# Performance work log

Hardware: AMD Instinct MI355X
Metric: run time of the kernel (lower is better)

## Reference

```python
import jax, jax.numpy as jnp
from jax import lax

D_MODEL = 1024
BATCH = 16
SEQ = 4096
DEPTH = 4

GRID_W = 64
CTX_LEN = 256
N_MIXERS = 2
N_GLA_LAYERS = (DEPTH + 1) // 2
N_MLA_LAYERS = DEPTH // 2
EPS = 1e-6

GLA_HEADS = 4
GLA_DK = D_MODEL // 2 // GLA_HEADS
GLA_DV = D_MODEL // GLA_HEADS
GLA_GATE_RANK = 16
GLA_GATE_NORMALIZER = 16.0
GLA_CHUNK = 64
GLA_IN = 2 * GLA_HEADS * GLA_DK + 2 * GLA_HEADS * GLA_DV

MLA_HEADS = 8
MLA_NOPE = 128
MLA_ROPE = 64
MLA_QK = MLA_NOPE + MLA_ROPE
MLA_V = 128
MLA_Q_RANK = 384
MLA_KV_RANK = 256
MLA_DOWN = MLA_Q_RANK + MLA_KV_RANK + MLA_ROPE
ROPE_THETA = 10000.0
ROPE_FREQS = MLA_ROPE // 4
Q_BLOCK = 128

D_FF = 2816
CONV_W = 3


def rmsnorm(x, g):
    xf = x.astype(jnp.float32)
    y = xf * lax.rsqrt(jnp.mean(xf * xf, axis=-1, keepdims=True) + EPS)
    return (y * g.astype(jnp.float32)).astype(x.dtype)


def ada_modulation(cond, w, b):
    m = jax.nn.silu(cond) @ w + b
    return jnp.split(m, 6, axis=-1)


def modulate(x, g, shift, scale):
    return rmsnorm(x, g) * (1 + scale[..., None, :]) + shift[..., None, :]


def axial_rope_tables(length):
    rows = length // GRID_W
    t = jnp.arange(rows * GRID_W)
    row = (t // GRID_W).astype(jnp.float32)
    col = (t % GRID_W).astype(jnp.float32)
    inv = ROPE_THETA ** (-jnp.arange(ROPE_FREQS, dtype=jnp.float32) / ROPE_FREQS)
    ang = jnp.stack([row[:, None] * inv, col[:, None] * inv], axis=1)
    return jnp.cos(ang)[:, None], jnp.sin(ang)[:, None]


def apply_axial_rope(x, cos, sin):
    xr = x.astype(jnp.float32).reshape(*x.shape[:-1], 2, 2, ROPE_FREQS)
    x1, x2 = xr[..., 0, :], xr[..., 1, :]
    out = jnp.stack([x1 * cos - x2 * sin, x1 * sin + x2 * cos], axis=-2)
    return out.reshape(x.shape).astype(x.dtype)


def gla_project(h, w_in):
    B, L, _ = h.shape
    q, k, v, r = jnp.split(h @ w_in, [GLA_HEADS * GLA_DK, 2 * GLA_HEADS * GLA_DK,
                                      2 * GLA_HEADS * GLA_DK + GLA_HEADS * GLA_DV], axis=-1)
    q = q.reshape(B, L, GLA_HEADS, GLA_DK) * (GLA_DK ** -0.5)
    k = k.reshape(B, L, GLA_HEADS, GLA_DK)
    v = v.reshape(B, L, GLA_HEADS, GLA_DV)
    return q, k, v, r


def gla_log_decay(h, w1, w2, b):
    z = ((h @ w1) @ w2 + b).astype(jnp.float32)
    return (jax.nn.log_sigmoid(z) / GLA_GATE_NORMALIZER).reshape(*h.shape[:-1], GLA_HEADS, GLA_DK)


def gla_chunked(q, k, v, g, s0):
    B, L, H, _ = q.shape
    n = L // GLA_CHUNK
    def chunks(a):
        return a.reshape(B, n, GLA_CHUNK, H, a.shape[-1]).astype(jnp.float32)
    qc, kc, vc, gc = chunks(q), chunks(k), chunks(v), chunks(g)
    b = jnp.cumsum(gc, axis=2)
    b_last = b[:, :, -1:]
    q_dec = qc * jnp.exp(b)
    k_intra = kc * jnp.exp(-b)
    k_state = kc * jnp.exp(b_last - b)
    mask = jnp.tril(jnp.ones((GLA_CHUNK, GLA_CHUNK), dtype=bool))
    scores = jnp.where(mask, jnp.einsum('bnthd,bnshd->bnhts', q_dec, k_intra), 0.0)
    o_intra = jnp.einsum('bnhts,bnshv->bnthv', scores, vc)

    def step(S, xs):
        qd, ks, vv, bl = xs
        o = jnp.einsum('bthd,bhdv->bthv', qd, S)
        S = S * jnp.exp(bl)[..., None] + jnp.einsum('bthd,bthv->bhdv', ks, vv)
        return S, o

    xs = (jnp.moveaxis(q_dec, 1, 0), jnp.moveaxis(k_state, 1, 0),
          jnp.moveaxis(vc, 1, 0), jnp.moveaxis(b_last[:, :, 0], 1, 0))
    s_final, o_inter = lax.scan(step, s0.astype(jnp.float32), xs)
    o = o_intra + jnp.moveaxis(o_inter, 0, 1)
    return o.reshape(B, L, H, v.shape[-1]).astype(v.dtype), s_final


def gla_bidirectional(q, k, v, g_fwd, g_bwd, s_fwd0, s_bwd0):
    o_f, s_f = gla_chunked(q, k, v, g_fwd, s_fwd0)
    flip = lambda a: jnp.flip(a, axis=1)
    o_b, s_b = gla_chunked(flip(q), flip(k), flip(v), flip(g_bwd), s_bwd0)
    return o_f + flip(o_b), s_f, s_b


def gla_output(o, r, out_norm, w_out):
    B, L = o.shape[:2]
    o = rmsnorm(o, out_norm).reshape(B, L, GLA_HEADS * GLA_DV)
    return (o * jax.nn.silu(r)) @ w_out


def gla_mixer(h, hc, w_in, gate_w1, gate_w2, gate_b, out_norm, w_out, need_ctx_out):
    B = h.shape[0]
    s0 = jnp.zeros((B, GLA_HEADS, GLA_DK, GLA_DV), jnp.float32)
    qc, kc, vc, rc = gla_project(hc, w_in)
    gfc = gla_log_decay(hc, gate_w1[0], gate_w2[0], gate_b[0])
    gbc = gla_log_decay(hc, gate_w1[1], gate_w2[1], gate_b[1])
    oc, s_fwd, s_bwd = gla_bidirectional(qc, kc, vc, gfc, gbc, s0, s0)
    q, k, v, r = gla_project(h, w_in)
    gf = gla_log_decay(h, gate_w1[0], gate_w2[0], gate_b[0])
    gb = gla_log_decay(h, gate_w1[1], gate_w2[1], gate_b[1])
    o, _, _ = gla_bidirectional(q, k, v, gf, gb, s_fwd, s_bwd)
    out = gla_output(o, r, out_norm, w_out)
    out_c = gla_output(oc, rc, out_norm, w_out) if need_ctx_out else None
    return out, out_c


def split_norm(t, g):
    return jnp.concatenate([rmsnorm(t[..., :MLA_NOPE], g[:MLA_NOPE]),
                            rmsnorm(t[..., MLA_NOPE:], g[MLA_NOPE:])], axis=-1)


def mla_qkv(h, w_down, q_lora_norm, kv_lora_norm, w_uq, w_ukv, q_norm, k_norm, rope, want_q):
    B, L, _ = h.shape
    c_q, c_kv, k_pe = jnp.split(h @ w_down, [MLA_Q_RANK, MLA_Q_RANK + MLA_KV_RANK], axis=-1)
    kv = (rmsnorm(c_kv, kv_lora_norm) @ w_ukv).reshape(B, L, MLA_HEADS, MLA_NOPE + MLA_V)
    k_nope, v = kv[..., :MLA_NOPE], kv[..., MLA_NOPE:]
    k_nope = rmsnorm(k_nope, k_norm[:MLA_NOPE])
    k_pe = rmsnorm(k_pe, k_norm[MLA_NOPE:])[:, :, None, :]
    if rope is not None:
        k_pe = apply_axial_rope(k_pe, *rope)
    k = jnp.concatenate([k_nope, jnp.broadcast_to(k_pe, (B, L, MLA_HEADS, MLA_ROPE))], axis=-1)
    q = None
    if want_q:
        q = split_norm((rmsnorm(c_q, q_lora_norm) @ w_uq).reshape(B, L, MLA_HEADS, MLA_QK), q_norm)
        if rope is not None:
            q = jnp.concatenate([q[..., :MLA_NOPE], apply_axial_rope(q[..., MLA_NOPE:], *rope)], axis=-1)
    return q, k, v


def block_softmax_attention(q, k, v):
    B, L, H, Dh = q.shape
    nb = L // Q_BLOCK
    scale = Dh ** -0.5
    qb = jnp.moveaxis(q.reshape(B, nb, Q_BLOCK, H, Dh), 1, 0)
    def one(qblk):
        s = jnp.einsum('bqhd,bkhd->bhqk', qblk, k).astype(jnp.float32) * scale
        p = jax.nn.softmax(s, axis=-1).astype(v.dtype)
        return jnp.einsum('bhqk,bkhv->bqhv', p, v)
    o = lax.map(one, qb)
    return jnp.moveaxis(o, 0, 1).reshape(B, L, H, v.shape[-1])


def mla_mixer(h, hc, w_down, q_lora_norm, kv_lora_norm, w_uq, w_ukv, q_norm, k_norm, w_out, rope, need_ctx_out):
    B, L, _ = h.shape
    qc, kc, vc = mla_qkv(hc, w_down, q_lora_norm, kv_lora_norm, w_uq, w_ukv, q_norm, k_norm, None, need_ctx_out)
    q, k, v = mla_qkv(h, w_down, q_lora_norm, kv_lora_norm, w_uq, w_ukv, q_norm, k_norm, rope, True)
    o = block_softmax_attention(q, jnp.concatenate([kc, k], axis=1), jnp.concatenate([vc, v], axis=1))
    out = o.reshape(B, L, MLA_HEADS * MLA_V) @ w_out
    out_c = None
    if need_ctx_out:
        oc = block_softmax_attention(qc, kc, vc)
        out_c = oc.reshape(B, hc.shape[1], MLA_HEADS * MLA_V) @ w_out
    return out, out_c


def depthwise_conv3(u, w, b):
    up = jnp.pad(u, ((0, 0), (1, 1), (0, 0)))
    return up[:, :-2] * w[0] + up[:, 1:-1] * w[1] + up[:, 2:] * w[2] + b


def conv_ffn(h, w_up, conv_w, conv_b, w_down):
    u = depthwise_conv3(h @ w_up, conv_w, conv_b)
    a, g = jnp.split(u, 2, axis=-1)
    return (jax.nn.silu(g) * a) @ w_down


def setup_inputs(seed: int = 0) -> dict:
    key = jax.random.key(seed)
    ks = jax.random.split(key, 32)
    nrm = lambda k, shape, s: jax.random.normal(k, shape, jnp.float32) * s
    gain = lambda k, shape: 1.0 + 0.05 * jax.random.normal(k, shape, jnp.float32)
    return {
        'x': nrm(ks[0], (BATCH, SEQ, D_MODEL), 1.0),
        'c': nrm(ks[1], (BATCH, D_MODEL), 1.0),
        'ctx': nrm(ks[2], (BATCH, CTX_LEN, D_MODEL), 1.0),
        'c_ctx': nrm(ks[3], (D_MODEL,), 1.0),
        'w_ada': nrm(ks[4], (DEPTH, D_MODEL, 6 * D_MODEL), 0.5 * D_MODEL ** -0.5),
        'b_ada': nrm(ks[5], (DEPTH, 6 * D_MODEL), 0.02),
        'norm_mix': gain(ks[6], (DEPTH, D_MODEL)),
        'norm_ffn': gain(ks[7], (DEPTH, D_MODEL)),
        'gla_w_in': nrm(ks[8], (N_GLA_LAYERS, D_MODEL, GLA_IN), D_MODEL ** -0.5),
        'gla_gate_w1': nrm(ks[9], (N_GLA_LAYERS, 2, D_MODEL, GLA_GATE_RANK), D_MODEL ** -0.5),
        'gla_gate_w2': nrm(ks[10], (N_GLA_LAYERS, 2, GLA_GATE_RANK, GLA_HEADS * GLA_DK), GLA_GATE_RANK ** -0.5),
        'gla_gate_b': nrm(ks[11], (N_GLA_LAYERS, 2, GLA_HEADS * GLA_DK), 0.1),
        'gla_out_norm': gain(ks[12], (N_GLA_LAYERS, GLA_DV)),
        'gla_w_out': nrm(ks[13], (N_GLA_LAYERS, GLA_HEADS * GLA_DV, D_MODEL), (GLA_HEADS * GLA_DV) ** -0.5),
        'mla_w_down': nrm(ks[14], (N_MLA_LAYERS, D_MODEL, MLA_DOWN), D_MODEL ** -0.5),
        'mla_q_lora_norm': gain(ks[15], (N_MLA_LAYERS, MLA_Q_RANK)),
        'mla_kv_lora_norm': gain(ks[16], (N_MLA_LAYERS, MLA_KV_RANK)),
        'mla_w_uq': nrm(ks[17], (N_MLA_LAYERS, MLA_Q_RANK, MLA_HEADS * MLA_QK), MLA_Q_RANK ** -0.5),
        'mla_w_ukv': nrm(ks[18], (N_MLA_LAYERS, MLA_KV_RANK, MLA_HEADS * (MLA_NOPE + MLA_V)), MLA_KV_RANK ** -0.5),
        'mla_q_norm': gain(ks[19], (N_MLA_LAYERS, MLA_QK)),
        'mla_k_norm': gain(ks[20], (N_MLA_LAYERS, MLA_QK)),
        'mla_w_out': nrm(ks[21], (N_MLA_LAYERS, MLA_HEADS * MLA_V, D_MODEL), (MLA_HEADS * MLA_V) ** -0.5),
        'ffn_w_up': nrm(ks[22], (DEPTH, D_MODEL, 2 * D_FF), D_MODEL ** -0.5),
        'ffn_conv_w': nrm(ks[23], (DEPTH, CONV_W, 2 * D_FF), CONV_W ** -0.5),
        'ffn_conv_b': nrm(ks[24], (DEPTH, 2 * D_FF), 0.02),
        'ffn_w_down': nrm(ks[25], (DEPTH, D_FF, D_MODEL), D_FF ** -0.5),
    }


def reference(x, c, ctx, c_ctx, w_ada, b_ada, norm_mix, norm_ffn,
              gla_w_in, gla_gate_w1, gla_gate_w2, gla_gate_b, gla_out_norm, gla_w_out,
              mla_w_down, mla_q_lora_norm, mla_kv_lora_norm, mla_w_uq, mla_w_ukv,
              mla_q_norm, mla_k_norm, mla_w_out,
              ffn_w_up, ffn_conv_w, ffn_conv_b, ffn_w_down):
    rope = axial_rope_tables(x.shape[1])
    xc = ctx
    for i in range(DEPTH):
        last = i == DEPTH - 1
        j = i // N_MIXERS
        sh1, sc1, g1, sh2, sc2, g2 = ada_modulation(c, w_ada[i], b_ada[i])
        csh1, csc1, cg1, csh2, csc2, cg2 = ada_modulation(c_ctx, w_ada[i], b_ada[i])
# ... rest of the reference not shown
```

## Files before the change

kernel.hip:

```cpp
#include <hip/hip_runtime.h>
#include <hip/hip_cooperative_groups.h>
#include <cstdio>
#include <cstdint>
namespace cg = cooperative_groups;

#ifndef MK_MULTI
#define MK_MULTI 0
#endif

#define LAS __attribute__((address_space(3)))
#define DI __device__ __forceinline__
typedef unsigned short bf16_t;
typedef short bf16x8 __attribute__((ext_vector_type(8)));
typedef short s16x4 __attribute__((ext_vector_type(4)));
typedef float f32x2 __attribute__((ext_vector_type(2)));
typedef float f32x4 __attribute__((ext_vector_type(4)));
typedef float f32x16 __attribute__((ext_vector_type(16)));
typedef unsigned u32x2 __attribute__((ext_vector_type(2)));
typedef unsigned u32x4 __attribute__((ext_vector_type(4)));

constexpr int DM = 1024, NB = 16, SEQ = 4096, CTXL = 256;
constexpr int TL = NB * SEQ, TC = NB * CTXL, MR = TL + TC;
constexpr int KEYS = CTXL + SEQ;
constexpr int DFF = 2816, DFFH = 1408;
// ... 134 lines not shown
        E.template prefetch<KIND>(pre, cur, wr, wc, fr, fq, ui & 1);
        for (int t = 0; t < nt; t += 2) {
            const bool last = (t == nt - 2);
            const char* a1 = cA + (size_t)(t + 1) * kstep;
            const char* a2 = last ? nA : cA + (size_t)(t + 2) * kstep; const char* b2 = last ? nB : cB + (size_t)(t + 2) * kstep;
            const char* a3 = a2 + kstep; const char* b3 = b2 + kstep;
            PG8_LDB(B0, 0, 0); PG8_SCHED; PG8_LDA(At, 0, 0); PG8_STAGE(PG8_SA(1, 1), a1 + hstepA, voffA);
            PG8_WAIT_L(8); PG8_BAR; PG8_WAIT_L(0); PG8_MMA(0, 0, At, B0); PG8_BAR; PG8_SCHED;
            PG8_LDB(B1, 0, 1); PG8_STAGE(PG8_SB(0, 0), b2, voffB);
            PG8_BAR; PG8_WAIT_L(0); PG8_MMA(0, 1, At, B1); PG8_BAR;
            PG8_LDA(At, 0, 1); PG8_STAGE(PG8_SA(0, 0), a2, voffA);
            PG8_BAR; PG8_WAIT_L(0); PG8_MMA(1, 0, At, B0); PG8_BAR; PG8_SCHED;
            PG8_STAGE(PG8_SB(0, 1), b2 + hstepB, voffB);
            PG8_WAIT_V(6); PG8_BAR; PG8_MMA(1, 1, At, B1); PG8_BAR;
            PG8_LDB(B0, 1, 0); PG8_SCHED; PG8_LDA(At, 1, 0); PG8_STAGE(PG8_SA(0, 1), a2 + hstepA, voffA);
            PG8_WAIT_L(8); PG8_BAR; PG8_WAIT_L(0); PG8_MMA(0, 0, At, B0); PG8_BAR; PG8_SCHED;
            PG8_LDB(B1, 1, 1); PG8_STAGE(PG8_SB(1, 0), b3, voffB);
            PG8_BAR; PG8_WAIT_L(0); PG8_MMA(0, 1, At, B1); PG8_BAR;
            PG8_LDA(At, 1, 1); PG8_STAGE(PG8_SA(1, 0), a3, voffA);
            PG8_BAR; PG8_WAIT_L(0); PG8_MMA(1, 0, At, B0); PG8_BAR; PG8_SCHED;
            PG8_STAGE(PG8_SB(1, 1), b3 + hstepB, voffB);
            PG8_WAIT_V(6); PG8_BAR; PG8_MMA(1, 1, At, B1); PG8_BAR;
        }
        E.template run<KIND>(acc, pre, cur, wr, wc, fr, fq, ui & 1);
        if (!has_next) break;
#pragma unroll
        for (int a = 0; a < 2; ++a)
#pragma unroll
            for (int b = 0; b < 2; ++b)
#pragma unroll
                for (int m = 0; m < 4; ++m)
#pragma unroll
                    for (int n = 0; n < 2; ++n) acc[a][b][m][n] = (f32x4){0.f, 0.f, 0.f, 0.f};
        cur = nxt; cA = nA; cB = nB; ++ui;
    }
    PG8_WAIT_V(0);
    if (wr == 0) PG8_BAR;
    PG8_BAR;
#undef PG8_SA
#undef PG8_SB
#undef PG8_STAGE
#undef PG8_LDA
#undef PG8_LDB
#undef PG8_MMA
#undef PG8_WAIT_V
#undef PG8_WAIT_L
#undef PG8_BAR
// ... 71 lines not shown
#define OP_G(dst, v) dst = SILU2(v)
#define OP_A(dst, v) dst *= v
#define CONV_W(BJ, Q) const LAS float* wp_ = wbuf + (BJ) * 640 + cl + 2 * (Q); \
            const f32x2 w0 = *(const LAS f32x2*)wp_, w1 = *(const LAS f32x2*)(wp_ + 128), w2 = *(const LAS f32x2*)(wp_ + 256), bb = *(const LAS f32x2*)(wp_ + 384), sw = *(const LAS f32x2*)(wp_ + 512);
        { CONV_W(1, 0) CONV_GROUP(1, 0, 0, OP_G); CONV_GROUP(1, 0, 1, OP_G); }
        { CONV_W(1, 1) CONV_GROUP(1, 1, 0, OP_G); CONV_GROUP(1, 1, 1, OP_G); }
        { CONV_W(1, 2) CONV_GROUP(1, 2, 0, OP_G); CONV_GROUP(1, 2, 1, OP_G); }
        { CONV_W(1, 3) CONV_GROUP(1, 3, 0, OP_G); CONV_GROUP(1, 3, 1, OP_G); }
        { CONV_W(0, 0) CONV_GROUP(0, 0, 0, OP_A); CONV_GROUP(0, 0, 1, OP_A); }
        { CONV_W(0, 1) CONV_GROUP(0, 1, 0, OP_A); CONV_GROUP(0, 1, 1, OP_A); }
        { CONV_W(0, 2) CONV_GROUP(0, 2, 0, OP_A); CONV_GROUP(0, 2, 1, OP_A); }
        { CONV_W(0, 3) CONV_GROUP(0, 3, 0, OP_A); CONV_GROUP(0, 3, 1, OP_A); }
#undef CONV_W
#undef CONV_GROUP
#undef OP_G
#undef OP_A
#undef SILU2
#undef H2
#define ST16(AI, MM) do { u32x4 w_; w_.x = cvt_pk_bf16(sg[AI][MM][0][0], sg[AI][MM][0][1]); w_.y = cvt_pk_bf16(sg[AI][MM][1][0], sg[AI][MM][1][1]); w_.z = cvt_pk_bf16(sg[AI][MM][2][0], sg[AI][MM][2][1]); w_.w = cvt_pk_bf16(sg[AI][MM][3][0], sg[AI][MM][3][1]); \
            *(u32x4*)(O + (size_t)(rowt + (AI) * 128 + (MM) * 16) * 2816 + u.pn * 128 + cl) = w_; } while (0)
        ST16(0, 0); ST16(0, 1); ST16(0, 2); ST16(0, 3); ST16(1, 0); ST16(1, 1); ST16(1, 2); ST16(1, 3);
#undef ST16
    }
    template <int K> static constexpr bool perm_of() { return K != EPI_RESID; }
    template <int kind> DI void prefetch(Pre& P, const pg8::Unit& u, int wr, int wc, int fr, int fq, int par) const {
        (void)P;
        if constexpr (kind == EPI_GLA_IN || kind == EPI_BF16 || kind == EPI_FFN_UP) {
            const float* rsb = (const float*)(kind == EPI_FFN_UP ? q4 : q3);
            if (rsb) {
                LAS float* pw = xch + PREW_F + (wr * 4 + wc) * 192;
                const int bidx = u.pm < 256 ? (u.pm >> 4) : 16;
                if (fq == 0) {
                    const float* rsp = rsb + u.pm * 256 + wr * 64 + fr;
#pragma unroll
                    for (int g = 0; g < 8; ++g) __builtin_amdgcn_global_load_lds((const unsigned*)(rsp + (g >> 2) * 128 + (g & 3) * 16), (LAS unsigned*)(pw + g * 16), 4, 0, 0);
                    if constexpr (kind != EPI_FFN_UP) {
                        const float* sw = (const float*)q4 + (size_t)bidx * 5632 + u.pn * 256 + (fr >> 3) * 128 + wc * 32 + (fr & 7) * 4;
                        __builtin_amdgcn_global_load_lds((const unsigned*)sw, (LAS unsigned*)(pw + 128), 16, 0, 0);
                    }
                }
                if constexpr (kind == EPI_FFN_UP) {
                    const int wid = wr * 4 + wc;
                    if (wid < 5) {
                        const float* cw = (const float*)q1; const float* cb = (const float*)q2; const float* shw = (const float*)q5 + (size_t)bidx * 5632 + u.pn * 256;
                        const int i4 = (wid * 64 + fq * 16 + fr) * 4, bjw = i4 / 640, rem = i4 % 640, kw = rem >> 7, c_ = rem & 127;
                        const float* srcw = kw < 3 ? cw + kw * 5632 + bjw * 2816 + u.pn * 128 + c_ : kw == 3 ? cb + bjw * 2816 + u.pn * 128 + c_ : shw + bjw * 128 + c_;
                        __builtin_amdgcn_global_load_lds((const unsigned*)srcw, (LAS unsigned*)(xch + WIMG_F + par * 1280 + wid * 256), 16, 0, 0);
                    }
                }
            }
        }
    }
    template <int kind> DI void run(const f32x4 (&acc)[2][2][4][2], const Pre& P, const pg8::Unit& u, int wr, int wc, int fr, int fq, int par) const {
        asm volatile("" : "+v"(fr), "+v"(fq));
        if constexpr (kind == EPI_FFN_UP) { ffn_up(acc, u, wr, wc, fr, fq, par); return; }
        if constexpr (kind == EPI_RESID) {
            const float* base_l = (const float*)q0; const float* base_c = (const float*)q1; float* out_l = (float*)q2; unsigned char* wsb = (unsigned char*)q3; float* out_c = (float*)(wsb + WS_XC);
            const float* modl = (const float*)q4; const float* gnext = (const float*)q5;
            const int bidx = u.pm < 256 ? (u.pm >> 4) : 16;
            const float* gv = modl + (size_t)bidx * 6144 + (ldc ? 5 * 1024 : 2 * 1024);
            const float* bp = u.pm < 256 ? base_l + (size_t)u.pm * 256 * 1024 : base_c + (size_t)(u.pm - 256) * 256 * 1024;
            float* op = u.pm < 256 ? out_l + (size_t)u.pm * 256 * 1024 : out_c + (size_t)(u.pm - 256) * 256 * 1024;
            const int col0 = u.pn * 256 + wc * 32 + 4 * fq;
            f32x4 gt[2][2], gn[2][2];
#pragma unroll
            for (int bj = 0; bj < 2; ++bj)
#pragma unroll
                for (int n = 0; n < 2; ++n) gt[bj][n] = *(const f32x4*)(gv + col0 + bj * 128 + n * 16);
            if (gnext) {
                const float* scn = ldc ? modl + (size_t)(17 + bidx) * 6144 + 1024 : modl + (size_t)bidx * 6144 + 4 * 1024;
#pragma unroll
                for (int bj = 0; bj < 2; ++bj)
#pragma unroll
                    for (int n = 0; n < 2; ++n) gn[bj][n] = *(const f32x4*)(gnext + col0 + bj * 128 + n * 16) * (*(const f32x4*)(scn + col0 + bj * 128 + n * 16) + 1.0f);
            }
            bf16_t* xs = (bf16_t*)(wsb + (ldc ? WS_H : WS_XSA)) + (size_t)u.pm * 256 * 1024;
            float* rs = (float*)(wsb + WS_RS) + (ldc ? MR : 0) + u.pm * 256;
#pragma unroll
            for (int ai = 0; ai < 2; ++ai)
#pragma unroll
                for (int m = 0; m < 4; ++m) {
                    const int rl = ai * 128 + wr * 64 + m * 16 + fr;
                    const size_t off = (size_t)rl * 1024 + col0;
                    float ssq = 0.f;
#pragma unroll
                    for (int bj = 0; bj < 2; ++bj)
#pragma unroll
                        for (int n = 0; n < 2; ++n) {
                            const f32x4 bs = *(const f32x4*)(bp + off + bj * 128 + n * 16);
                            const f32x4 xn = bs + gt[bj][n] * acc[ai][bj][m][n];
                            *(f32x4*)(op + off + bj * 128 + n * 16) = xn;
                            if (gnext) {
                                ssq += xn[0] * xn[0] + xn[1] * xn[1] + xn[2] * xn[2] + xn[3] * xn[3];
                                const f32x4 y = xn * gn[bj][n];
                                u32x2 w; w.x = cvt_pk_bf16(y[0], y[1]); w.y = cvt_pk_bf16(y[2], y[3]);
                                *(u32x2*)(xs + off + bj * 128 + n * 16) = w;
                            }
                        }
                    if (gnext) {
                        ssq += __shfl_xor(ssq, 16); ssq += __shfl_xor(ssq, 32);
                        if (fq == 0) unsafeAtomicAdd(rs + rl, ssq);
                    }
                }
            return;
        } else {
        bf16_t* O = (bf16_t*)q0; float* lr = (float*)q1; bf16_t* KB = (bf16_t*)q0; bf16_t* VB = (bf16_t*)q1;
        const int rowt = u.pm * 256 + wr * 64 + fr;
        f32x4 swv[2][2]; float rsv[2][4];
        if constexpr (kind == EPI_GLA_IN || kind == EPI_BF16) {
            if (q3) { const LAS float* pw = xch + PREW_F + (wr * 4 + wc) * 192;
#pragma unroll
                for (int g = 0; g < 8; ++g) rsv[g >> 2][g & 3] = pw[g * 16 + fr];
#pragma unroll
                for (int bj = 0; bj < 2; ++bj) { swv[bj][0] = *(const LAS f32x4*)(pw + 128 + bj * 32 + 8 * fq); swv[bj][1] = *(const LAS f32x4*)(pw + 128 + bj * 32 + 8 * fq + 4); } }
        }
#pragma unroll
        for (int ai = 0; ai < 2; ++ai)
#pragma unroll
            for (int m = 0; m < 4; ++m) {
                const int row = rowt + ai * 128 + m * 16;
#pragma unroll
                for (int bj = 0; bj < 2; ++bj) {
                    f32x4 v0 = acc[ai][bj][m][0], v1 = acc[ai][bj][m][1];
                    const int cin = bj * 128 + wc * 32 + 8 * fq;
                    if constexpr (kind == EPI_GLA_IN || kind == EPI_BF16) {
                        if (q3) {
// ... 198 lines not shown
    constexpr int QD = 0, KI = 17408, LRS = 34816, SEG = 38912;
    const int l15 = lane & 15, lq = lane >> 4, d0 = 2 * lane;
    if (tid < 256) *(LAS f32x4*)(lds + LRS + (tid >> 2) * 64 + (tid & 3) * 16) = S.lrv;
    __syncthreads();
    const LAS float* lrs = (const LAS float*)(lds + LRS);
    float bl0[8], bl1[8]; float cum0 = 0.f, cum1 = 0.f;
#pragma unroll
    for (int i = 0; i < 8; ++i) {
        const int s = wave * 8 + i;
        float z0 = S.gbias.x, z1 = S.gbias.y;
#pragma unroll
        for (int r4 = 0; r4 < 4; ++r4) { const f32x4 lv = *(const LAS f32x4*)(lrs + s * 16 + r4 * 4);
#pragma unroll
            for (int j = 0; j < 4; ++j) { z0 += lv[j] * S.w2r[r4 * 4 + j][0]; z1 += lv[j] * S.w2r[r4 * 4 + j][1]; } }
        const float g0 = (fminf(z0, 0.f) - __logf(1.0f + __expf(-fabsf(z0)))) * 0.0625f;
        const float g1 = (fminf(z1, 0.f) - __logf(1.0f + __expf(-fabsf(z1)))) * 0.0625f;
        cum0 += g0; cum1 += g1; bl0[i] = cum0; bl1[i] = cum1;
    }
    *(LAS f32x2*)(lds + SEG + (wave * 128 + d0) * 4) = (f32x2){cum0, cum1};
    __syncthreads();
    float off0 = 0.f, off1 = 0.f, tot0 = 0.f, tot1 = 0.f;
#pragma unroll
    for (int w = 0; w < 8; ++w) { const f32x2 t = *(const LAS f32x2*)(lds + SEG + (w * 128 + d0) * 4); tot0 += t.x; tot1 += t.y; if (w < wave) { off0 += t.x; off1 += t.y; } }
    if (wave == 0) *(f32x2*)(GE + (size_t)item * 128 + d0) = (f32x2){__expf(tot0), __expf(tot1)};
    {
        unsigned ks0[4], ks1[4];
        bf16_t* gq = GQ + (size_t)item * 8192;
#pragma unroll
        for (int i = 0; i < 8; ++i) {
            const int s = wave * 8 + i;
            const float b0 = off0 + bl0[i], b1 = off1 + bl1[i];
            const float q0 = bf_lo(S.qv[i]), q1 = bf_hi(S.qv[i]), k0 = bf_lo(S.kv[i]), k1 = bf_hi(S.kv[i]);
            const unsigned qd = cvt_pk_bf16(q0 * __expf(b0), q1 * __expf(b1));
            *(LAS unsigned*)(lds + QD + s * 272 + d0 * 2) = qd;
            *(unsigned*)(gq + s * 128 + d0) = qd;
            *(LAS unsigned*)(lds + KI + s * 272 + d0 * 2) = cvt_pk_bf16(k0 * __expf(-b0), k1 * __expf(-b1));
            const float e0 = k0 * __expf(tot0 - b0), e1 = k1 * __expf(tot1 - b1);
            if (i & 1) { ks0[i >> 1] = (ks0[i >> 1] & 0xffffu) | (cvt_pk_bf16(0.f, e0) & 0xffff0000u); ks1[i >> 1] = (ks1[i >> 1] & 0xffffu) | (cvt_pk_bf16(0.f, e1) & 0xffff0000u); }
            else { ks0[i >> 1] = cvt_pk_bf16(e0, 0.f) & 0xffffu; ks1[i >> 1] = cvt_pk_bf16(e1, 0.f) & 0xffffu; }
        }
        bf16_t* gk = GK + (size_t)item * 8192;
        *(u32x4*)(gk + d0 * 64 + wave * 8) = (u32x4){ks0[0], ks0[1], ks0[2], ks0[3]};
        *(u32x4*)(gk + (d0 + 1) * 64 + wave * 8) = (u32x4){ks1[0], ks1[1], ks1[2], ks1[3]};
    }
    __syncthreads();
    {
        bf16_t* gp = GP + (size_t)item * 4096;
        const int t0 = 16 * (wave >> 1);
#pragma unroll
        for (int j = 0; j < 2; ++j) {
            const int s0 = 16 * ((wave & 1) * 2 + j);
            f32x4 a4 = (f32x4){0.f, 0.f, 0.f, 0.f};
#pragma unroll
            for (int kk = 0; kk < 4; ++kk) {
                const bf16x8 af = *(const LAS bf16x8*)(lds + QD + (t0 + l15) * 272 + (kk * 32 + 8 * lq) * 2);
                const bf16x8 bf = *(const LAS bf16x8*)(lds + KI + (s0 + l15) * 272 + (kk * 32 + 8 * lq) * 2);
                a4 = __builtin_amdgcn_mfma_f32_16x16x32_bf16(af, bf, a4, 0, 0, 0);
            }
            const int sc = s0 + l15;
#pragma unroll
// ... 11 lines not shown
        if (item + G < NCHI) gp_load(B, item + G, qk, lr, w2, gb, tid, wave, d0);
        gp_item(A, item, GQ, GK, GP, GE, lds, tid, wave, lane);
        if (item + G < NCHI) {
            if (item + 2 * G < NCHI) gp_load(A, item + 2 * G, qk, lr, w2, gb, tid, wave, d0);
            gp_item(B, item + G, GQ, GK, GP, GE, lds, tid, wave, lane);
        }
    }
    __syncthreads();
}

DI void scan_phase(const bf16_t* vr, const bf16_t* GQ, const bf16_t* GK, const bf16_t* GP, const float* GE, bf16_t* of, bf16_t* ob, LAS unsigned char* lds) {
    constexpr int QD = 0, KST = 17408, VT = 35840, ST = 54272, PP = 89088, BL = 98304;
    const int tid = tid_opq(), wave = __builtin_amdgcn_readfirstlane(tid >> 6), lane = tid & 63;
    const int l31 = lane & 31, lh = lane >> 5;
    for (int item = blockIdx.x; item < 256; item += gridDim.x) {
        const int b = item >> 4, dir = (item >> 3) & 1, h = (item >> 1) & 3, dvh = item & 1;
        bf16_t* obuf = dir ? ob : of;
        const int d0 = 2 * lane;
        const int gi0 = ((b * 2 + dir) * 4 + h) * 68;
        f32x16 Sacc[2];
#pragma unroll
        for (int i = 0; i < 16; ++i) { Sacc[0][i] = 0.f; Sacc[1][i] = 0.f; }
        __syncthreads();
        for (int o = tid; o < 34816 / 16; o += NTHREADS) *(LAS u32x4*)(lds + ST + o * 16) = (u32x4){0u, 0u, 0u, 0u};
        const int vcol = h * 256 + dvh * 128 + d0;
        struct ScStage { u32x4 gq0, gq1, gk0, gk1, gp0; unsigned vv[8]; float ebv; } A, B;
        A.ebv = 0.f; B.ebv = 0.f;
#define SCAN_LOAD(S, c) do { int rb_, sg_; scan_rowbase(dir, b, (c), rb_, sg_); const size_t gi_ = (size_t)(gi0 + (c)); \
        S.gq0 = *(const u32x4*)(GQ + gi_ * 8192 + tid * 8); S.gq1 = *(const u32x4*)(GQ + gi_ * 8192 + 4096 + tid * 8); \
        S.gk0 = *(const u32x4*)(GK + gi_ * 8192 + tid * 8); S.gk1 = *(const u32x4*)(GK + gi_ * 8192 + 4096 + tid * 8); \
        S.gp0 = *(const u32x4*)(GP + gi_ * 4096 + tid * 8); if (tid < 128) S.ebv = GE[gi_ * 128 + tid]; \
        _Pragma("unroll") for (int i = 0; i < 8; ++i) S.vv[i] = *(const unsigned*)(vr + (size_t)(rb_ + sg_ * (wave * 8 + i)) * 2048 + vcol); } while (0)
#define SCAN_CHUNK(S, c) do { \
            int rowbase, sgn; scan_rowbase(dir, b, (c), rowbase, sgn); \
            { const int e0 = tid * 8, e1 = 4096 + tid * 8; \
              *(LAS u32x4*)(lds + QD + (e0 >> 7) * 272 + (e0 & 127) * 2) = S.gq0; *(LAS u32x4*)(lds + QD + (e1 >> 7) * 272 + (e1 & 127) * 2) = S.gq1; \
              *(LAS u32x4*)(lds + KST + (e0 >> 6) * 144 + (e0 & 63) * 2) = S.gk0; *(LAS u32x4*)(lds + KST + (e1 >> 6) * 144 + (e1 & 63) * 2) = S.gk1; \
              *(LAS u32x4*)(lds + PP + (e0 >> 6) * 144 + (e0 & 63) * 2) = S.gp0; \
              if (tid < 128) *(LAS float*)(lds + BL + tid * 4) = S.ebv; \
              unsigned vt0[4], vt1[4]; \
              _Pragma("unroll") for (int i = 0; i < 8; ++i) { \
                  if (i & 1) { vt0[i >> 1] = (vt0[i >> 1] & 0xffffu) | (S.vv[i] << 16); vt1[i >> 1] = (vt1[i >> 1] & 0xffffu) | (S.vv[i] & 0xffff0000u); } \
                  else { vt0[i >> 1] = S.vv[i] & 0xffffu; vt1[i >> 1] = S.vv[i] >> 16; } } \
              *(LAS u32x4*)(lds + VT + d0 * 144 + wave * 16) = (u32x4){vt0[0], vt0[1], vt0[2], vt0[3]}; \
              *(LAS u32x4*)(lds + VT + (d0 + 1) * 144 + wave * 16) = (u32x4){vt1[0], vt1[1], vt1[2], vt1[3]}; \
            } \
            __syncthreads();     \
// ... 79 lines not shown
        }
    }
}

DI void rope_cs(int tpos, int lane, float& cs, float& sn) {
    const int f = lane & 15; const int pos = (lane >> 5) ? (tpos & 63) : (tpos >> 6);
    const float inv = exp2f(-(float)f * (13.287712379549449f / 16.0f));
    const float ang = (float)pos * inv;
    const float kf = rintf(ang * 0.15915494309189535f);
    float r = fmaf(-kf, 6.2831854820251465f, ang); r = fmaf(-kf, -1.7484556000744883e-7f, r);
    cs = __cosf(r); sn = __sinf(r);
}
DI float rope_apply(float y, int lane, float cs, float sn) {
    const float pr = __shfl_xor(y, 16);
    return (lane & 16) ? (pr * sn + y * cs) : (y * cs - pr * sn);
}
DI int key_of_row(int row) {
    if (row < TL) { const int b = row >> 12; return b * KEYS + CTXL + (row & 4095); }
    const int rc = row - TL; const int b = rc >> 8; return b * KEYS + (rc & 255);
}

DI void mlamid_phase(const bf16_t* dn, const float* qln, const float* kvln, const float* knorm, bf16_t* cqn, bf16_t* ckvn, bf16_t* KB) {
    const int tid = tid_opq(), wave = tid >> 6, lane = tid & 63;
    for (int row = blockIdx.x * 8 + wave; row < MR; row += gridDim.x * 8) {
        const bf16_t* src = dn + (size_t)row * 768;
        unsigned q[3]; float ss = 0.f;
#pragma unroll
        for (int i = 0; i < 3; ++i) { q[i] = *(const unsigned*)(src + i * 128 + 2 * lane); const float a = bf_lo(q[i]), b = bf_hi(q[i]); ss += a * a + b * b; }
        ss = wave_sum(ss);
        float rstd = rsqrtf(ss * (1.0f / 384.0f) + 1e-6f);
#pragma unroll
        for (int i = 0; i < 3; ++i) { const int c = i * 128 + 2 * lane; *(unsigned*)(cqn + (size_t)row * 384 + c) = cvt_pk_bf16(bf_lo(q[i]) * rstd * qln[c], bf_hi(q[i]) * rstd * qln[c + 1]); }
        const u32x2 kvv = *(const u32x2*)(src + 384 + 4 * lane);
        const float k0 = bf_lo(kvv.x), k1 = bf_hi(kvv.x), k2 = bf_lo(kvv.y), k3 = bf_hi(kvv.y);
        ss = wave_sum(k0 * k0 + k1 * k1 + k2 * k2 + k3 * k3);
        rstd = rsqrtf(ss * (1.0f / 256.0f) + 1e-6f);
        { const f32x4 g = *(const f32x4*)(kvln + 4 * lane); u32x2 w; w.x = cvt_pk_bf16(k0 * rstd * g[0], k1 * rstd * g[1]); w.y = cvt_pk_bf16(k2 * rstd * g[2], k3 * rstd * g[3]);
          *(u32x2*)(ckvn + (size_t)row * 256 + 4 * lane) = w; }
        const float x = __uint_as_float(((unsigned)src[640 + lane]) << 16);
        ss = wave_sum(x * x);
        rstd = rsqrtf(ss * (1.0f / 64.0f) + 1e-6f);
        float y = x * rstd * knorm[128 + lane];
        if (row < TL) { float cs, sn; rope_cs(row & 4095, lane, cs, sn); y = rope_apply(y, lane, cs, sn); }
        const bf16_t yb = f2bf(y);
        bf16_t* kd = KB + (size_t)key_of_row(row) * 1536 + 128 + lane;
#pragma unroll
        for (int hh = 0; hh < 8; ++hh) kd[hh * 192] = yb;
    }
}

DI void qkprep_phase(bf16_t* Q, bf16_t* KB, const float* qnorm, const float* knorm) {
    const int tid = tid_opq(), wave = tid >> 6, lane = tid & 63;
    const float qn0 = qnorm[2 * lane], qn1 = qnorm[2 * lane + 1], qnr = qnorm[128 + lane];
    const float kn0 = knorm[2 * lane], kn1 = knorm[2 * lane + 1];
    for (int row = blockIdx.x * 8 + wave; row < MR; row += gridDim.x * 8) {
        float cs = 1.f, sn = 0.f;
        const bool lat = row < TL;
        if (lat) rope_cs(row & 4095, lane, cs, sn);
        bf16_t* qr = Q + (size_t)row * 1536;
        bf16_t* kr = KB + (size_t)key_of_row(row) * 1536;
        unsigned qa[8], ka[8]; bf16_t xq[8];
#pragma unroll
        for (int hh = 0; hh < 8; ++hh) { qa[hh] = *(const unsigned*)(qr + hh * 192 + 2 * lane); xq[hh] = qr[hh * 192 + 128 + lane]; ka[hh] = *(const unsigned*)(kr + hh * 192 + 2 * lane); }
        asm volatile("" ::: "memory");
#pragma unroll
        for (int hh = 0; hh < 8; ++hh) {
            const float xr = __uint_as_float(((unsigned)xq[hh]) << 16);
            const float a0 = bf_lo(qa[hh]), a1 = bf_hi(qa[hh]), c0 = bf_lo(ka[hh]), c1 = bf_hi(ka[hh]);
            const float s1 = wave_sum(a0 * a0 + a1 * a1), s2 = wave_sum(xr * xr), s3 = wave_sum(c0 * c0 + c1 * c1);
            const float r1 = rsqrtf(s1 * (1.0f / 128.0f) + 1e-6f), r2 = rsqrtf(s2 * (1.0f / 64.0f) + 1e-6f), r3 = rsqrtf(s3 * (1.0f / 128.0f) + 1e-6f);
// ... 35 lines not shown
    for (int r = 0; r < 16; ++r) p0[r] = __builtin_amdgcn_exp2f(p0[r]);
}
DI void finishSM(f32x16& p0, f32x16& p1, float alpha, float& l_reg, bf16x8& pa0, bf16x8& pa1, bf16x8& pa2, bf16x8& pa3) {
#pragma unroll
    for (int r = 0; r < 16; ++r) p1[r] = __builtin_amdgcn_exp2f(p1[r]);
    float ps = 0;
#pragma unroll
    for (int r = 0; r < 16; ++r) ps += p0[r];
#pragma unroll
    for (int r = 0; r < 16; ++r) ps += p1[r];
    { auto rr = __builtin_amdgcn_permlane32_swap(__float_as_uint(ps), __float_as_uint(ps), false, false);
      ps = __uint_as_float(rr[0]) + __uint_as_float(rr[1]); }
    l_reg = l_reg * alpha + ps;
#define PK4(P, BASE, OUT) do { unsigned a0 = cvtpk(P[BASE + 0], P[BASE + 1]), a1 = cvtpk(P[BASE + 2], P[BASE + 3]);   \
    unsigned b0 = cvtpk(P[BASE + 4], P[BASE + 5]), b1 = cvtpk(P[BASE + 6], P[BASE + 7]);                              \
    auto r0 = __builtin_amdgcn_permlane32_swap(a0, b0, false, false); auto r1 = __builtin_amdgcn_permlane32_swap(a1, b1, false, false); \
    u32x4 w = {r0[0], r1[0], r0[1], r1[1]}; OUT = *reinterpret_cast<bf16x8*>(&w); } while (0)
    PK4(p0, 0, pa0); PK4(p0, 8, pa1); PK4(p1, 0, pa2); PK4(p1, 8, pa3);
#undef PK4
}
DI void qkt(f32x16& p0, f32x16& p1, const char* Ks, const bf16x8* qr, int r32, int hi) {
#pragma unroll
    for (int r = 0; r < 16; ++r) { p0[r] = 0.f; p1[r] = 0.f; }
#pragma unroll
    for (int d0 = 0; d0 < 12; ++d0) { const int cb = (d0 * 16 + hi * 8) * 2;
        const bf16x8 b0 = *reinterpret_cast<const bf16x8*>(Ks + KSWZ(r32, cb));
        const bf16x8 b1 = *reinterpret_cast<const bf16x8*>(Ks + KSWZ(32 + r32, cb));
        p0 = __builtin_amdgcn_mfma_f32_32x32x16_bf16(b0, qr[d0], p0, 0, 0, 0);
        p1 = __builtin_amdgcn_mfma_f32_32x32x16_bf16(b1, qr[d0], p1, 0, 0, 0); }
}
DI int v_st(int k, int c) { const int kk = (k & ~0xC) | ((k & 4) << 1) | ((k & 8) >> 1); return ((kk >> 3) * 4 + (c >> 5)) * 512 + ((kk & 7) * 32 + (c & 31)) * 2; }
DI int v_rd_base(int lane) { return ((lane & 3) << 3) | (((lane >> 2) & 3) << 6) | (((lane >> 4) & 1) << 5) | (((lane >> 5) & 1) << 8); }
constexpr int v_rd_off(int d0, int ks, int half) { return d0 * 512 + ks * 4096 + half * 2048; }
template <int OFF> DI s16x4 tr_read(int vb) { s16x4 r; asm volatile("ds_read_b64_tr_b16 %0, %1 offset:%2" : "=&v"(r) : "v"(vb), "i"(OFF) : "memory"); return r; }
template <int D0> DI void pv_one(f32x16& od, int vb, bf16x8 pa0, bf16x8 pa1, bf16x8 pa2, bf16x8 pa3) {
    const s16x4 l0 = tr_read<v_rd_off(D0, 0, 0)>(vb), h0 = tr_read<v_rd_off(D0, 0, 1)>(vb), l1 = tr_read<v_rd_off(D0, 1, 0)>(vb), h1 = tr_read<v_rd_off(D0, 1, 1)>(vb);
    const s16x4 l2 = tr_read<v_rd_off(D0, 2, 0)>(vb), h2 = tr_read<v_rd_off(D0, 2, 1)>(vb), l3 = tr_read<v_rd_off(D0, 3, 0)>(vb), h3 = tr_read<v_rd_off(D0, 3, 1)>(vb);
    asm volatile("s_waitcnt lgkmcnt(0)" ::: "memory"); SBAR();
#define PK(L, H) (bf16x8){L[0], L[1], L[2], L[3], H[0], H[1], H[2], H[3]}
    od = __builtin_amdgcn_mfma_f32_32x32x16_bf16(pa0, PK(l0, h0), od, 0, 0, 0);
    od = __builtin_amdgcn_mfma_f32_32x32x16_bf16(pa1, PK(l1, h1), od, 0, 0, 0);
    od = __builtin_amdgcn_mfma_f32_32x32x16_bf16(pa2, PK(l2, h2), od, 0, 0, 0);
    od = __builtin_amdgcn_mfma_f32_32x32x16_bf16(pa3, PK(l3, h3), od, 0, 0, 0);
#undef PK
}
DI void pv_d0(f32x16* o, int vb, bf16x8 pa0, bf16x8 pa1, bf16x8 pa2, bf16x8 pa3) {
    pv_one<0>(o[0], vb, pa0, pa1, pa2, pa3); pv_one<1>(o[1], vb, pa0, pa1, pa2, pa3); pv_one<2>(o[2], vb, pa0, pa1, pa2, pa3); pv_one<3>(o[3], vb, pa0, pa1, pa2, pa3);
}
DI void attn_body(const bf16_t* __restrict__ Qb, const bf16_t* __restrict__ Kh, const bf16_t* __restrict__ Vh, bf16_t* __restrict__ Ob, int seq, char* lds) {
    const int tid = tid_opq(), wid = tid >> 6, lane = tid & 63, r32 = lane & 31, hi = lane >> 5;
    char* V_lds = lds; char* K_lds = lds + 2 * SHM_V;
    float* wsf = (float*)(lds + 2 * SHM_V + 2 * SHM_K) + wid * 64; float* li_l = wsf; float* al_l = wsf + 32;
// ... 222 lines not shown
                    else if (kind == EPI_UKV) pg8::gemm_phase<Epi, EPI_UKV>(lds, g, S, E);
                    else pg8::gemm_phase<Epi, EPI_FFN_UP>(lds, g, S, E);
                    __syncthreads();
                }
            } else if (op == 3) {
                scan_phase((const bf16_t*)(ws + WS_VR), (const bf16_t*)(ws + WS_GQ), (const bf16_t*)(ws + WS_GK), (const bf16_t*)(ws + WS_GP), (const float*)(ws + WS_GE),
                           hbuf, (bf16_t*)(ws + WS_QK), lds);
            } else if (op == 9) {
                gateprep_phase((const bf16_t*)(ws + WS_QK), (const float*)(ws + WS_LR), p.in[opq(10)] + (size_t)j * 2 * 16 * 512, p.in[opq(11)] + (size_t)j * 2 * 512,
                               (bf16_t*)(ws + WS_GQ), (bf16_t*)(ws + WS_GK), (bf16_t*)(ws + WS_GP), (float*)(ws + WS_GE), lds);
            } else if (op == 4) {
                glapost_phase(hbuf, (const bf16_t*)(ws + WS_QK), (const bf16_t*)(ws + WS_VR), p.in[opq(12)] + j * 256, hbuf);
            } else if (op == 5) {
                mlamid_phase((const bf16_t*)(ws + WS_DN), p.in[opq(15)] + j * 384, p.in[opq(16)] + j * 256, p.in[opq(20)] + j * 192, (bf16_t*)(ws + WS_CQN), (bf16_t*)(ws + WS_CKVN), (bf16_t*)(ws + WS_KB));
            } else if (op == 6) {
                qkprep_phase((bf16_t*)(ws + WS_QRAW), (bf16_t*)(ws + WS_KB), p.in[opq(19)] + j * 192, p.in[opq(20)] + j * 192);
            } else if (op == 7) {
                attn_phase((const bf16_t*)(ws + WS_QRAW), (const bf16_t*)(ws + WS_KB), (const bf16_t*)(ws + WS_VB), hbuf, (char*)smem, layer == 3 ? 2048 : 2048 + 128);
            } else if (op == 8) {
                fixup_phase((const float*)(ws + WS_HALO), p.in[opq(23)] + (size_t)layer * 3 * 2 * DFF, p.in[opq(24)] + (size_t)layer * 2 * DFF, (bf16_t*)(ws + WS_ACT));
            }
            }
        }
        if (ph + 1 < p.ph_hi) { if (ph == 0) grid.sync(); else xcd_barrier(xbar); }
    }
}

extern "C" void kernel_launch(void* const* d_in, const int* in_sizes, int n_in, void* d_out, int out_size, void* d_ws, size_t ws_size, hipStream_t stream) {
    static int grid = 0;
    if (grid == 0) {
        if (n_in != 26 || ws_size < WS_END) { fprintf(stderr, "kernel_launch: n_in %d ws %zu (need %zu)\n", n_in, ws_size, (size_t)WS_END); grid = -1; return; }
        int dev = 0, cus = 0, per_cu = 0;
        hipGetDevice(&dev);
        hipDeviceGetAttribute(&cus, hipDeviceAttributeMultiprocessorCount, dev);
        if (hipFuncSetAttribute((const void*)mega, hipFuncAttributeMaxDynamicSharedMemorySize, LDS_BYTES) != hipSuccess) { fprintf(stderr, "kernel_launch: hipFuncSetAttribute failed\n"); grid = -1; return; }
        if (hipOccupancyMaxActiveBlocksPerMultiprocessor(&per_cu, (const void*)mega, NTHREADS, LDS_BYTES) != hipSuccess || per_cu < 1) { fprintf(stderr, "kernel_launch: occupancy query %d\n", per_cu); per_cu = 1; }
        (void)hipGetLastError();
        grid = cus * per_cu;
        fprintf(stderr, "kernel_launch: grid %d (cus %d x %d)\n", grid, cus, per_cu);
    }
    if (grid < 0) return;
    Params p{};
    for (int i = 0; i < 26; ++i) p.in[i] = (const float*)d_in[i];
    p.in[26] = (const float*)d_out; p.in[27] = (const float*)d_ws;
    (void)hipMemsetAsync((unsigned char*)d_ws + WS_BAR, 0, 16384, stream);
#if MK_MULTI
    for (int ph = 0; ph < NPH; ++ph) {
// ... 11 lines not shown
```

Before: 13.95 ms.

## Software-pipeline several phases and cut transcendental work in gate prep

Several unrelated changes land together. The residual epilogue now double-buffers its base-row loads with a new column layout (perm enabled for all kinds), and wave-staggered barriers are added around the GEMM epilogue. The QK^T loop prefetches K fragments two steps ahead behind sched barriers, and the MLA mid phase batches four rows per wave with the norm weights hoisted. Gate prep replaces several expf calls with reciprocals of the already computed exponentials. The grid.sync condition also changes, which may alter which phase boundaries use a full grid sync versus an XCD barrier, a correctness risk.

New measurement: 13.39 ms. -4.0%, faster.

```diff
diff --git a/kernel.hip b/kernel.hip
--- a/kernel.hip
+++ b/kernel.hip
@@ -180,7 +180,9 @@
             PG8_STAGE(PG8_SB(1, 1), b3 + hstepB, voffB);
             PG8_WAIT_V(6); PG8_BAR; PG8_MMA(1, 1, At, B1); PG8_BAR;
         }
+        if (wr == 0) { PG8_BAR; asm volatile("" ::: "memory"); }
         E.template run<KIND>(acc, pre, cur, wr, wc, fr, fq, ui & 1);
+        if (wr == 1) { asm volatile("" ::: "memory"); PG8_BAR; }
         if (!has_next) break;
 #pragma unroll
         for (int a = 0; a < 2; ++a)
@@ -298,7 +300,7 @@
         ST16(0, 0); ST16(0, 1); ST16(0, 2); ST16(0, 3); ST16(1, 0); ST16(1, 1); ST16(1, 2); ST16(1, 3);
 #undef ST16
     }
-    template <int K> static constexpr bool perm_of() { return K != EPI_RESID; }
+    template <int K> static constexpr bool perm_of() { return true; }
     template <int kind> DI void prefetch(Pre& P, const pg8::Unit& u, int wr, int wc, int fr, int fq, int par) const {
         (void)P;
         if constexpr (kind == EPI_GLA_IN || kind == EPI_BF16 || kind == EPI_FFN_UP) {
@@ -337,47 +339,42 @@
             const float* gv = modl + (size_t)bidx * 6144 + (ldc ? 5 * 1024 : 2 * 1024);
             const float* bp = u.pm < 256 ? base_l + (size_t)u.pm * 256 * 1024 : base_c + (size_t)(u.pm - 256) * 256 * 1024;
             float* op = u.pm < 256 ? out_l + (size_t)u.pm * 256 * 1024 : out_c + (size_t)(u.pm - 256) * 256 * 1024;
-            const int col0 = u.pn * 256 + wc * 32 + 4 * fq;
+            const int col0 = u.pn * 256 + wc * 32 + 8 * fq;
             f32x4 gt[2][2], gn[2][2];
 #pragma unroll
             for (int bj = 0; bj < 2; ++bj)
 #pragma unroll
-                for (int n = 0; n < 2; ++n) gt[bj][n] = *(const f32x4*)(gv + col0 + bj * 128 + n * 16);
+                for (int n = 0; n < 2; ++n) gt[bj][n] = *(const f32x4*)(gv + col0 + bj * 128 + n * 4);
             if (gnext) {
                 const float* scn = ldc ? modl + (size_t)(17 + bidx) * 6144 + 1024 : modl + (size_t)bidx * 6144 + 4 * 1024;
 #pragma unroll
                 for (int bj = 0; bj < 2; ++bj)
 #pragma unroll
-                    for (int n = 0; n < 2; ++n) gn[bj][n] = *(const f32x4*)(gnext + col0 + bj * 128 + n * 16) * (*(const f32x4*)(scn + col0 + bj * 128 + n * 16) + 1.0f);
+                    for (int n = 0; n < 2; ++n) gn[bj][n] = *(const f32x4*)(gnext + col0 + bj * 128 + n * 4) * (*(const f32x4*)(scn + col0 + bj * 128 + n * 4) + 1.0f);
             }
             bf16_t* xs = (bf16_t*)(wsb + (ldc ? WS_H : WS_XSA)) + (size_t)u.pm * 256 * 1024;
             float* rs = (float*)(wsb + WS_RS) + (ldc ? MR : 0) + u.pm * 256;
-#pragma unroll
-            for (int ai = 0; ai < 2; ++ai)
-#pragma unroll
-                for (int m = 0; m < 4; ++m) {
-                    const int rl = ai * 128 + wr * 64 + m * 16 + fr;
-                    const size_t off = (size_t)rl * 1024 + col0;
-                    float ssq = 0.f;
-#pragma unroll
-                    for (int bj = 0; bj < 2; ++bj)
-#pragma unroll
-                        for (int n = 0; n < 2; ++n) {
-                            const f32x4 bs = *(const f32x4*)(bp + off + bj * 128 + n * 16);
-                            const f32x4 xn = bs + gt[bj][n] * acc[ai][bj][m][n];
-                            *(f32x4*)(op + off + bj * 128 + n * 16) = xn;
-                            if (gnext) {
-                                ssq += xn[0] * xn[0] + xn[1] * xn[1] + xn[2] * xn[2] + xn[3] * xn[3];
-                                const f32x4 y = xn * gn[bj][n];
-                                u32x2 w; w.x = cvt_pk_bf16(y[0], y[1]); w.y = cvt_pk_bf16(y[2], y[3]);
-                                *(u32x2*)(xs + off + bj * 128 + n * 16) = w;
-                            }
-                        }
-                    if (gnext) {
-                        ssq += __shfl_xor(ssq, 16); ssq += __shfl_xor(ssq, 32);
-                        if (fq == 0) unsafeAtomicAdd(rs + rl, ssq);
-                    }
-                }
+            f32x4 bsA[4], bsB[4];
+#define RS_LOAD(K, DST) do { const size_t off_ = (size_t)(((K) >> 2) * 128 + wr * 64 + ((K) & 3) * 16 + fr) * 1024 + col0; \
+                _Pragma("unroll") for (int q_ = 0; q_ < 4; ++q_) DST[q_] = *(const f32x4*)(bp + off_ + (q_ >> 1) * 128 + (q_ & 1) * 4); } while (0)
+#define RS_DO(K, SRC) do { const int ai_ = (K) >> 2, m_ = (K) & 3; const int rl = ai_ * 128 + wr * 64 + m_ * 16 + fr; const size_t off = (size_t)rl * 1024 + col0; float ssq = 0.f; \
+                _Pragma("unroll") for (int q_ = 0; q_ < 4; ++q_) { const int bj = q_ >> 1, n = q_ & 1; \
+                    const f32x4 xn = SRC[q_] + gt[bj][n] * acc[ai_][bj][m_][n]; \
+                    *(f32x4*)(op + off + bj * 128 + n * 4) = xn; \
+                    if (gnext) { ssq += xn[0] * xn[0] + xn[1] * xn[1] + xn[2] * xn[2] + xn[3] * xn[3]; const f32x4 y = xn * gn[bj][n]; \
+                        u32x2 w; w.x = cvt_pk_bf16(y[0], y[1]); w.y = cvt_pk_bf16(y[2], y[3]); *(u32x2*)(xs + off + bj * 128 + n * 4) = w; } } \
+                if (gnext) { ssq += __shfl_xor(ssq, 16); ssq += __shfl_xor(ssq, 32); if (fq == 0) unsafeAtomicAdd(rs + rl, ssq); } } while (0)
+            RS_LOAD(0, bsA);
+            RS_LOAD(1, bsB); RS_DO(0, bsA);
+            RS_LOAD(2, bsA); RS_DO(1, bsB);
+            RS_LOAD(3, bsB); RS_DO(2, bsA);
+            RS_LOAD(4, bsA); RS_DO(3, bsB);
+            RS_LOAD(5, bsB); RS_DO(4, bsA);
+            RS_LOAD(6, bsA); RS_DO(5, bsB);
+            RS_LOAD(7, bsB); RS_DO(6, bsA);
+            RS_DO(7, bsB);
+#undef RS_LOAD
+#undef RS_DO
             return;
         } else {
         bf16_t* O = (bf16_t*)q0; float* lr = (float*)q1; bf16_t* KB = (bf16_t*)q0; bf16_t* VB = (bf16_t*)q1;
@@ -622,7 +619,8 @@
     float off0 = 0.f, off1 = 0.f, tot0 = 0.f, tot1 = 0.f;
 #pragma unroll
     for (int w = 0; w < 8; ++w) { const f32x2 t = *(const LAS f32x2*)(lds + SEG + (w * 128 + d0) * 4); tot0 += t.x; tot1 += t.y; if (w < wave) { off0 += t.x; off1 += t.y; } }
-    if (wave == 0) *(f32x2*)(GE + (size_t)item * 128 + d0) = (f32x2){__expf(tot0), __expf(tot1)};
+    const float et0 = __expf(tot0), et1 = __expf(tot1);
+    if (wave == 0) *(f32x2*)(GE + (size_t)item * 128 + d0) = (f32x2){et0, et1};
     {
         unsigned ks0[4], ks1[4];
         bf16_t* gq = GQ + (size_t)item * 8192;
@@ -631,11 +629,12 @@
             const int s = wave * 8 + i;
             const float b0 = off0 + bl0[i], b1 = off1 + bl1[i];
             const float q0 = bf_lo(S.qv[i]), q1 = bf_hi(S.qv[i]), k0 = bf_lo(S.kv[i]), k1 = bf_hi(S.kv[i]);
-            const unsigned qd = cvt_pk_bf16(q0 * __expf(b0), q1 * __expf(b1));
+            const float eb0 = __expf(b0), eb1 = __expf(b1), ib0 = __builtin_amdgcn_rcpf(eb0), ib1 = __builtin_amdgcn_rcpf(eb1);
+            const unsigned qd = cvt_pk_bf16(q0 * eb0, q1 * eb1);
             *(LAS unsigned*)(lds + QD + s * 272 + d0 * 2) = qd;
             *(unsigned*)(gq + s * 128 + d0) = qd;
-            *(LAS unsigned*)(lds + KI + s * 272 + d0 * 2) = cvt_pk_bf16(k0 * __expf(-b0), k1 * __expf(-b1));
-            const float e0 = k0 * __expf(tot0 - b0), e1 = k1 * __expf(tot1 - b1);
+            *(LAS unsigned*)(lds + KI + s * 272 + d0 * 2) = cvt_pk_bf16(k0 * ib0, k1 * ib1);
+            const float e0 = k0 * (et0 * ib0), e1 = k1 * (et1 * ib1);
             if (i & 1) { ks0[i >> 1] = (ks0[i >> 1] & 0xffffu) | (cvt_pk_bf16(0.f, e0) & 0xffff0000u); ks1[i >> 1] = (ks1[i >> 1] & 0xffffu) | (cvt_pk_bf16(0.f, e1) & 0xffff0000u); }
             else { ks0[i >> 1] = cvt_pk_bf16(e0, 0.f) & 0xffffu; ks1[i >> 1] = cvt_pk_bf16(e1, 0.f) & 0xffffu; }
         }
@@ -693,7 +692,8 @@
 #pragma unroll
         for (int i = 0; i < 16; ++i) { Sacc[0][i] = 0.f; Sacc[1][i] = 0.f; }
         __syncthreads();
-        for (int o = tid; o < 34816 / 16; o += NTHREADS) *(LAS u32x4*)(lds + ST + o * 16) = (u32x4){0u, 0u, 0u, 0u};
+        { unsigned z_ = 0u; asm volatile("" : "+v"(z_));
+          for (int o = tid; o < 34816 / 16; o += NTHREADS) *(LAS u32x4*)(lds + ST + o * 16) = (u32x4){z_, z_, z_, z_}; }
         const int vcol = h * 256 + dvh * 128 + d0;
         struct ScStage { u32x4 gq0, gq1, gk0, gk1, gp0; unsigned vv[8]; float ebv; } A, B;
         A.ebv = 0.f; B.ebv = 0.f;
@@ -819,30 +819,43 @@
 
 DI void mlamid_phase(const bf16_t* dn, const float* qln, const float* kvln, const float* knorm, bf16_t* cqn, bf16_t* ckvn, bf16_t* KB) {
     const int tid = tid_opq(), wave = tid >> 6, lane = tid & 63;
-    for (int row = blockIdx.x * 8 + wave; row < MR; row += gridDim.x * 8) {
-        const bf16_t* src = dn + (size_t)row * 768;
-        unsigned q[3]; float ss = 0.f;
-#pragma unroll
-        for (int i = 0; i < 3; ++i) { q[i] = *(const unsigned*)(src + i * 128 + 2 * lane); const float a = bf_lo(q[i]), b = bf_hi(q[i]); ss += a * a + b * b; }
-        ss = wave_sum(ss);
-        float rstd = rsqrtf(ss * (1.0f / 384.0f) + 1e-6f);
-#pragma unroll
-        for (int i = 0; i < 3; ++i) { const int c = i * 128 + 2 * lane; *(unsigned*)(cqn + (size_t)row * 384 + c) = cvt_pk_bf16(bf_lo(q[i]) * rstd * qln[c], bf_hi(q[i]) * rstd * qln[c + 1]); }
-        const u32x2 kvv = *(const u32x2*)(src + 384 + 4 * lane);
-        const float k0 = bf_lo(kvv.x), k1 = bf_hi(kvv.x), k2 = bf_lo(kvv.y), k3 = bf_hi(kvv.y);
-        ss = wave_sum(k0 * k0 + k1 * k1 + k2 * k2 + k3 * k3);
-        rstd = rsqrtf(ss * (1.0f / 256.0f) + 1e-6f);
-        { const f32x4 g = *(const f32x4*)(kvln + 4 * lane); u32x2 w; w.x = cvt_pk_bf16(k0 * rstd * g[0], k1 * rstd * g[1]); w.y = cvt_pk_bf16(k2 * rstd * g[2], k3 * rstd * g[3]);
-          *(u32x2*)(ckvn + (size_t)row * 256 + 4 * lane) = w; }
-        const float x = __uint_as_float(((unsigned)src[640 + lane]) << 16);
-        ss = wave_sum(x * x);
-        rstd = rsqrtf(ss * (1.0f / 64.0f) + 1e-6f);
-        float y = x * rstd * knorm[128 + lane];
-        if (row < TL) { float cs, sn; rope_cs(row & 4095, lane, cs, sn); y = rope_apply(y, lane, cs, sn); }
-        const bf16_t yb = f2bf(y);
-        bf16_t* kd = KB + (size_t)key_of_row(row) * 1536 + 128 + lane;
-#pragma unroll
-        for (int hh = 0; hh < 8; ++hh) kd[hh * 192] = yb;
+    float gq[6];
+#pragma unroll
+    for (int i = 0; i < 3; ++i) { gq[2 * i] = qln[i * 128 + 2 * lane]; gq[2 * i + 1] = qln[i * 128 + 2 * lane + 1]; }
+    const f32x4 gkv = *(const f32x4*)(kvln + 4 * lane);
+    const float gpe = knorm[128 + lane];
+    for (int row0 = (blockIdx.x * 8 + wave) * 4; row0 < MR; row0 += gridDim.x * 32) {
+        unsigned q[4][3]; u32x2 kvv[4]; bf16_t pe[4];
+#pragma unroll
+        for (int r = 0; r < 4; ++r) { const bf16_t* src = dn + (size_t)(row0 + r) * 768;
+#pragma unroll
+            for (int i = 0; i < 3; ++i) q[r][i] = *(const unsigned*)(src + i * 128 + 2 * lane);
+            kvv[r] = *(const u32x2*)(src + 384 + 4 * lane); pe[r] = src[640 + lane]; }
+#pragma unroll
+        for (int r = 0; r < 4; ++r) {
+            const int row = row0 + r;
+            float ss = 0.f;
+#pragma unroll
+            for (int i = 0; i < 3; ++i) { const float a = bf_lo(q[r][i]), b = bf_hi(q[r][i]); ss += a * a + b * b; }
+            ss = wave_sum(ss);
+            float rstd = rsqrtf(ss * (1.0f / 384.0f) + 1e-6f);
+#pragma unroll
+            for (int i = 0; i < 3; ++i) *(unsigned*)(cqn + (size_t)row * 384 + i * 128 + 2 * lane) = cvt_pk_bf16(bf_lo(q[r][i]) * rstd * gq[2 * i], bf_hi(q[r][i]) * rstd * gq[2 * i + 1]);
+            const float k0 = bf_lo(kvv[r].x), k1 = bf_hi(kvv[r].x), k2 = bf_lo(kvv[r].y), k3 = bf_hi(kvv[r].y);
+            ss = wave_sum(k0 * k0 + k1 * k1 + k2 * k2 + k3 * k3);
+            rstd = rsqrtf(ss * (1.0f / 256.0f) + 1e-6f);
+            { u32x2 w; w.x = cvt_pk_bf16(k0 * rstd * gkv[0], k1 * rstd * gkv[1]); w.y = cvt_pk_bf16(k2 * rstd * gkv[2], k3 * rstd * gkv[3]);
+              *(u32x2*)(ckvn + (size_t)row * 256 + 4 * lane) = w; }
+            const float x = __uint_as_float(((unsigned)pe[r]) << 16);
+            ss = wave_sum(x * x);
+            rstd = rsqrtf(ss * (1.0f / 64.0f) + 1e-6f);
+            float y = x * rstd * gpe;
+            if (row < TL) { float cs, sn; rope_cs(row & 4095, lane, cs, sn); y = rope_apply(y, lane, cs, sn); }
+            const bf16_t yb = f2bf(y);
+            bf16_t* kd = KB + (size_t)key_of_row(row) * 1536 + 128 + lane;
+#pragma unroll
+            for (int hh = 0; hh < 8; ++hh) kd[hh * 192] = yb;
+        }
     }
 }
 
@@ -924,12 +937,18 @@
 DI void qkt(f32x16& p0, f32x16& p1, const char* Ks, const bf16x8* qr, int r32, int hi) {
 #pragma unroll
     for (int r = 0; r < 16; ++r) { p0[r] = 0.f; p1[r] = 0.f; }
-#pragma unroll
-    for (int d0 = 0; d0 < 12; ++d0) { const int cb = (d0 * 16 + hi * 8) * 2;
-        const bf16x8 b0 = *reinterpret_cast<const bf16x8*>(Ks + KSWZ(r32, cb));
-        const bf16x8 b1 = *reinterpret_cast<const bf16x8*>(Ks + KSWZ(32 + r32, cb));
-        p0 = __builtin_amdgcn_mfma_f32_32x32x16_bf16(b0, qr[d0], p0, 0, 0, 0);
-        p1 = __builtin_amdgcn_mfma_f32_32x32x16_bf16(b1, qr[d0], p1, 0, 0, 0); }
+    bf16x8 ka[3], kb[3];
+#define QK_RD(D0, SLOT) do { const int cb_ = ((D0) * 16 + hi * 8) * 2; ka[SLOT] = *reinterpret_cast<const bf16x8*>(Ks + KSWZ(r32, cb_)); kb[SLOT] = *reinterpret_cast<const bf16x8*>(Ks + KSWZ(32 + r32, cb_)); } while (0)
+    QK_RD(0, 0); QK_RD(1, 1);
+    __builtin_amdgcn_sched_barrier(0);
+#pragma unroll
+    for (int d0 = 0; d0 < 12; ++d0) {
+        if (d0 + 2 < 12) QK_RD(d0 + 2, (d0 + 2) % 3);
+        p0 = __builtin_amdgcn_mfma_f32_32x32x16_bf16(ka[d0 % 3], qr[d0], p0, 0, 0, 0);
+        p1 = __builtin_amdgcn_mfma_f32_32x32x16_bf16(kb[d0 % 3], qr[d0], p1, 0, 0, 0);
+        __builtin_amdgcn_sched_barrier(0);
+    }
+#undef QK_RD
 }
 DI int v_st(int k, int c) { const int kk = (k & ~0xC) | ((k & 4) << 1) | ((k & 8) >> 1); return ((kk >> 3) * 4 + (c >> 5)) * 512 + ((kk & 7) * 32 + (c & 31)) * 2; }
 DI int v_rd_base(int lane) { return ((lane & 3) << 3) | (((lane >> 2) & 3) << 6) | (((lane >> 4) & 1) << 5) | (((lane >> 5) & 1) << 8); }
@@ -1198,7 +1217,7 @@
             }
             }
         }
-        if (ph + 1 < p.ph_hi) { if (ph == 0) grid.sync(); else xcd_barrier(xbar); }
+        if (ph + 1 < p.ph_hi) { if (p.ph_lo < 0) grid.sync(); else xcd_barrier(xbar); }
     }
 }
 
```
